# Kernel tuning notes

Hardware: AMD Instinct MI355X
Metric: run time of the kernel (lower is better)

## Reference

```python
import math
import jax, jax.numpy as jnp
from jax import lax
import numpy as np

D_MODEL = 1024
BATCH = 4
SEQ = 4096
DEPTH = 2

PLE_DIM = 256
HEAD_DIM = 64
ROPE_THETA = 10000.0
Q_BLOCK = 128
NEG = -1e30
BIG = 1e30
EPS = 1e-6
H_A = 8
W_A = H_A * HEAD_DIM
FORGET_BIAS_MEAN = 4.0
H_B = 8
G_B = 2
W_B = H_B * HEAD_DIM
KV_B = G_B * HEAD_DIM
L_CMP = 32
CMP_STRIDE = 16
CMP_HIDDEN = 256
L_SEL = 64
TOP_N = 16
SEL_Q_BLOCK = 64
WINDOW = 512
H_C = 4
DH_C = HEAD_DIM
W_C = H_C * 2 * DH_C
N_BRANCH = 3
SPLIT_SIZES = (W_A, W_A, W_A, H_A, W_A,
               W_B, KV_B, KV_B, KV_B, KV_B, KV_B, KV_B, 3 * H_B, W_B,
               2 * H_C * DH_C, 2 * H_C * DH_C, W_C, W_C,
               N_BRANCH * D_MODEL)
N_IN = sum(SPLIT_SIZES)


def rmsnorm(x, g):
    xf = x.astype(jnp.float32)
    y = xf * lax.rsqrt(jnp.mean(xf * xf, axis=-1, keepdims=True) + EPS)
    return (y * g.astype(jnp.float32)).astype(x.dtype)


def rope(t, positions):
    half = t.shape[-1] // 2
    inv_freq = ROPE_THETA ** (-jnp.arange(half, dtype=jnp.float32) / half)
    ang = positions.astype(jnp.float32)[:, :, None, None] * inv_freq
    cos, sin = jnp.cos(ang), jnp.sin(ang)
    tf = t.astype(jnp.float32)
    t1, t2 = tf[..., :half], tf[..., half:]
    return jnp.concatenate([t1 * cos - t2 * sin, t2 * cos + t1 * sin], axis=-1).astype(t.dtype)


def split_cols(proj):
    points = np.cumsum(np.array(SPLIT_SIZES))[:-1].tolist()
    return jnp.split(proj, points, axis=-1)


def forgetting_attention(q, k, v, logf):
    B, S, H, Dh = q.shape
    nb = S // Q_BLOCK
    scale = Dh ** -0.5
    c = jnp.cumsum(logf, axis=1)
    c_keys = c.transpose(0, 2, 1)
    q_blocks = q.reshape(B, nb, Q_BLOCK, H, Dh).transpose(1, 0, 2, 3, 4)
    c_blocks = c.reshape(B, nb, Q_BLOCK, H).transpose(1, 0, 3, 2)
    kpos = jnp.arange(S)

    def block(args):
        n, qi, ci = args
        s = jnp.einsum('bqhd,bkhd->bhqk', qi, k, preferred_element_type=jnp.float32) * scale
        s = s + ci[..., None] - c_keys[:, :, None, :]
        qpos = n * Q_BLOCK + jnp.arange(Q_BLOCK)
        mask = kpos[None, :] <= qpos[:, None]
        prob = jax.nn.softmax(jnp.where(mask, s, NEG), axis=-1)
        return jnp.einsum('bhqk,bkhd->bqhd', prob.astype(v.dtype), v)

    out = lax.map(block, (jnp.arange(nb), q_blocks, c_blocks))
    return out.transpose(1, 0, 2, 3, 4).reshape(B, S, H, Dh)


def compress_blocks(t, pe, w1, b1, w2):
    B, S, G, Dh = t.shape
    n_c = (S - L_CMP) // CMP_STRIDE + 1
    idx = jnp.arange(n_c)[:, None] * CMP_STRIDE + jnp.arange(L_CMP)[None, :]
    blocks = t[:, idx] + pe[None, None, :, None, :]
    flat = blocks.transpose(0, 1, 3, 2, 4).reshape(B, n_c, G, L_CMP * Dh)
    hid = jax.nn.silu(flat @ w1 + b1)
    return hid @ w2


def nsa_attention(q, q_rot, k_cmp, v_cmp, k_sel, v_sel, k_win, v_win, gates):
    B, S, H, Dh = q.shape
    G = k_sel.shape[2]
    hpg = H // G
    scale = Dh ** -0.5
    n_c = k_cmp.shape[1]
    n_sel = S // L_SEL
    top_n = min(TOP_N, n_sel)
    t = jnp.arange(S)

    qg = q.reshape(B, S, G, hpg, Dh)
    s_c = jnp.einsum('bsghd,bcgd->bghsc', qg, k_cmp, preferred_element_type=jnp.float32) * scale
    c_end = jnp.arange(n_c) * CMP_STRIDE + L_CMP - 1
    mask_c = c_end[None, :] <= t[:, None]
    p_c = jax.nn.softmax(jnp.where(mask_c, s_c, NEG), axis=-1) * mask_c
    o_cmp = jnp.einsum('bghsc,bcgd->bsghd', p_c.astype(v_cmp.dtype), v_cmp).reshape(B, S, H, Dh)

    c_start = jnp.arange(n_c) * CMP_STRIDE
    j_start = jnp.arange(n_sel) * L_SEL
    cover = ((c_start[:, None] < j_start[None, :] + L_SEL)
             & (c_start[:, None] + L_CMP > j_start[None, :])).astype(jnp.float32)
    imp = jnp.einsum('bghsc,cj->bgsj', p_c, cover)
    jj = jnp.arange(n_sel)[None, :]
    tb = (t // L_SEL)[:, None]
    valid = jj <= tb
    forced = (jj == 0) | (jj == tb) | (jj == tb - 1)
    score = jnp.where(forced, BIG, jnp.where(valid, imp, -BIG))
    _, sel_idx = lax.top_k(score, top_n)

    ks_blk = k_sel.reshape(B, n_sel, L_SEL, G, Dh).transpose(0, 3, 1, 2, 4)
    vs_blk = v_sel.reshape(B, n_sel, L_SEL, G, Dh).transpose(0, 3, 1, 2, 4)
    nqb = S // SEL_Q_BLOCK
    q_sb = q_rot.reshape(B, nqb, SEL_Q_BLOCK, G, hpg, Dh).transpose(1, 0, 3, 2, 4, 5)
    idx_sb = sel_idx.reshape(B, G, nqb, SEL_Q_BLOCK, top_n).transpose(2, 0, 1, 3, 4)
    bi = jnp.arange(B)[:, None, None, None]
    gi = jnp.arange(G)[None, :, None, None]

    def sel_block(args):
        n, qi, ii = args
        kg = ks_blk[bi, gi, ii]
        vg = vs_blk[bi, gi, ii]
        s = jnp.einsum('bgqhd,bgqnld->bghqnl', qi, kg, preferred_element_type=jnp.float32) * scale
        kpos = ii[..., None] * L_SEL + jnp.arange(L_SEL)
        qpos = n * SEL_Q_BLOCK + jnp.arange(SEL_Q_BLOCK)
        mask = kpos <= qpos[None, None, :, None, None]
        s = jnp.where(mask[:, :, None], s, NEG).reshape(B, G, hpg, SEL_Q_BLOCK, top_n * L_SEL)
        prob = jax.nn.softmax(s, axis=-1).reshape(B, G, hpg, SEL_Q_BLOCK, top_n, L_SEL)
        return jnp.einsum('bghqnl,bgqnld->bqghd', prob.astype(vg.dtype), vg)

    o_sel = lax.map(sel_block, (jnp.arange(nqb), q_sb, idx_sb))
    o_sel = o_sel.transpose(1, 0, 2, 3, 4, 5).reshape(B, S, H, Dh)

    kw_pad = jnp.pad(k_win, ((0, 0), (WINDOW, 0), (0, 0), (0, 0)))
    vw_pad = jnp.pad(v_win, ((0, 0), (WINDOW, 0), (0, 0), (0, 0)))
    nwb = S // Q_BLOCK
    q_wb = q_rot.reshape(B, nwb, Q_BLOCK, G, hpg, Dh).transpose(1, 0, 2, 3, 4, 5)
    ii_ = jnp.arange(Q_BLOCK)[:, None]
    jw = jnp.arange(Q_BLOCK + WINDOW)[None, :]
    band = (jw > ii_) & (jw <= ii_ + WINDOW)

    def win_block(args):
        n, qi = args
        kk = lax.dynamic_slice_in_dim(kw_pad, n * Q_BLOCK, Q_BLOCK + WINDOW, axis=1)
        vv = lax.dynamic_slice_in_dim(vw_pad, n * Q_BLOCK, Q_BLOCK + WINDOW, axis=1)
        s = jnp.einsum('bqghd,bkgd->bghqk', qi, kk, preferred_element_type=jnp.float32) * scale
        mask = band & (n * Q_BLOCK + jw - WINDOW >= 0)
        prob = jax.nn.softmax(jnp.where(mask, s, NEG), axis=-1)
        return jnp.einsum('bghqk,bkgd->bqghd', prob.astype(vv.dtype), vv)

    o_win = lax.map(win_block, (jnp.arange(nwb), q_wb))
    o_win = o_win.transpose(1, 0, 2, 3, 4, 5).reshape(B, S, H, Dh)

    return gates[..., 0:1] * o_cmp + gates[..., 1:2] * o_sel + gates[..., 2:3] * o_win


def differential_attention(q, k, v, lam, lam_init, subln_g):
    B, S, H, _, Dh = q.shape
    nb = S // Q_BLOCK
    scale = Dh ** -0.5
    q_blocks = q.reshape(B, nb, Q_BLOCK, H, 2, Dh).transpose(1, 0, 2, 3, 4, 5)
    kpos = jnp.arange(S)

    def block(args):
        n, qi = args
        s = jnp.einsum('bqhmd,bkhmd->bhmqk', qi, k, preferred_element_type=jnp.float32) * scale
        qpos = n * Q_BLOCK + jnp.arange(Q_BLOCK)
        mask = kpos[None, :] <= qpos[:, None]
        prob = jax.nn.softmax(jnp.where(mask, s, NEG), axis=-1)
        w = prob[:, :, 0] - lam * prob[:, :, 1]
        return jnp.einsum('bhqk,bkhe->bqhe', w.astype(v.dtype), v)

    out = lax.map(block, (jnp.arange(nb), q_blocks))
    out = out.transpose(1, 0, 2, 3, 4).reshape(B, S, H, 2 * Dh)
    return rmsnorm(out, subln_g) * (1.0 - lam_init)


def setup_inputs(seed: int = 0) -> dict:
    key = jax.random.key(seed)
    ks = jax.random.split(key, 24)
    f32 = jnp.float32

    def nrm(k, shape, scale):
        return jax.random.normal(k, shape, f32) * scale

    x = nrm(ks[0], (BATCH, SEQ, D_MODEL), 1.0)
    p = nrm(ks[1], (DEPTH, BATCH, SEQ, PLE_DIM), 1.0)
    offset = jax.random.randint(ks[2], (BATCH, 1), 0, 1024, dtype=jnp.int32)
    positions = offset + jnp.arange(SEQ, dtype=jnp.int32)[None, :]
    return {
        'x': x,
        'p': p,
        'positions': positions,
        'norm_g': 1.0 + nrm(ks[3], (DEPTH, D_MODEL), 0.02),
        'w_in': nrm(ks[4], (DEPTH, D_MODEL, N_IN), D_MODEL ** -0.5),
        'b_forget': FORGET_BIAS_MEAN + nrm(ks[5], (DEPTH, H_A), 0.5),
        'cmp_pe_k': nrm(ks[6], (DEPTH, L_CMP, HEAD_DIM), 0.1),
        'cmp_w1_k': nrm(ks[7], (DEPTH, L_CMP * HEAD_DIM, CMP_HIDDEN), (L_CMP * HEAD_DIM) ** -0.5),
        'cmp_b1_k': nrm(ks[8], (DEPTH, CMP_HIDDEN), 0.01),
        'cmp_w2_k': nrm(ks[9], (DEPTH, CMP_HIDDEN, HEAD_DIM), CMP_HIDDEN ** -0.5),
        'cmp_pe_v': nrm(ks[10], (DEPTH, L_CMP, HEAD_DIM), 0.1),
        'cmp_w1_v': nrm(ks[11], (DEPTH, L_CMP * HEAD_DIM, CMP_HIDDEN), (L_CMP * HEAD_DIM) ** -0.5),
        'cmp_b1_v': nrm(ks[12], (DEPTH, CMP_HIDDEN), 0.01),
        'cmp_w2_v': nrm(ks[13], (DEPTH, CMP_HIDDEN, HEAD_DIM), CMP_HIDDEN ** -0.5),
        'diff_lam': nrm(ks[14], (DEPTH, 4, DH_C), 0.1),
        'diff_subln_g': 1.0 + nrm(ks[15], (DEPTH, 2 * DH_C), 0.02),
        'w_br_a': nrm(ks[16], (DEPTH, W_A, D_MODEL), W_A ** -0.5),
        'w_br_b': nrm(ks[17], (DEPTH, W_B, D_MODEL), W_B ** -0.5),
        'w_br_c': nrm(ks[18], (DEPTH, W_C, D_MODEL), W_C ** -0.5),
        'w_out': nrm(ks[19], (DEPTH, D_MODEL, D_MODEL), D_MODEL ** -0.5),
        'w_ple': nrm(ks[20], (DEPTH, PLE_DIM, D_MODEL), PLE_DIM ** -0.5),
        'w_ple_gate': nrm(ks[21], (DEPTH, D_MODEL, D_MODEL), D_MODEL ** -0.5),
        'final_g': 1.0 + nrm(ks[22], (D_MODEL,), 0.02),
    }


def reference(x, p, positions, norm_g, w_in, b_forget, cmp_pe_k, cmp_w1_k, cmp_b1_k, cmp_w2_k,
              cmp_pe_v, cmp_w1_v, cmp_b1_v, cmp_w2_v, diff_lam, diff_subln_g,
              w_br_a, w_br_b, w_br_c, w_out, w_ple, w_ple_gate, final_g):
    B, S, D = x.shape
    for i in range(DEPTH):
        h = rmsnorm(x, norm_g[i])
        proj = jnp.einsum('bsd,dn->bsn', h, w_in[i])
        (qa, ka, va, fa, za,
         qb, kcb, vcb, ksb, vsb, kwb, vwb, gb, zb,
         qc, kc, vc, zc, mg) = split_cols(proj)

        logf = jax.nn.log_sigmoid(fa.astype(jnp.float32) + b_forget[i].astype(jnp.float32))
        ya = forgetting_attention(qa.reshape(B, S, H_A, HEAD_DIM), ka.reshape(B, S, H_A, HEAD_DIM),
                                  va.reshape(B, S, H_A, HEAD_DIM), logf)
        ya = ya.reshape(B, S, W_A) * jax.nn.silu(za)

# ... rest of the reference not shown
```

## Files before the change

kernel.hip:

```cpp
#include <hip/hip_runtime.h>
#include <hip/hip_cooperative_groups.h>
#include <cstdio>
#include <cstdint>

typedef unsigned short bf16;
typedef short bf16x8 __attribute__((ext_vector_type(8)));
typedef float f32x4 __attribute__((ext_vector_type(4)));
typedef float f32x16 __attribute__((ext_vector_type(16)));
typedef unsigned u32x4 __attribute__((ext_vector_type(4)));
typedef unsigned u32x2 __attribute__((ext_vector_type(2)));

constexpr int BATCH = 4, SEQ = 4096, DM = 1024, M = BATCH * SEQ, DEPTH = 2, NIN = 8992, NP = 6144;
constexpr float EPS = 1e-6f;
constexpr float LOG2E = 1.4426950408889634f;
constexpr float C2 = 0.125f * LOG2E;
constexpr size_t MiB = 1u << 20;
constexpr size_t OFF_CTL = 0;
constexpr size_t OFF_WIN = 1 * MiB, OFF_WMG = 13 * MiB, OFF_WBR = 19 * MiB, OFF_CW1 = 22 * MiB, OFF_CW2 = 24 * MiB, OFF_CB1 = 24 * MiB + 128 * 1024;
constexpr size_t OFF_WOUT = 25 * MiB, OFF_WPG = 29 * MiB, OFF_WPL = 33 * MiB;
constexpr size_t OFF_XB = 34 * MiB, OFF_ZA = 66 * MiB, OFF_ZB = 82 * MiB, OFF_ZC = 98 * MiB;
constexpr size_t OFF_COS = 114 * MiB, OFF_SIN = 116 * MiB, OFF_PB = 118 * MiB;
constexpr size_t OFF_LOGF = 134 * MiB, OFF_CF = 134 * MiB + 512 * 1024, OFF_GATES = 135 * MiB, OFF_SSP = 136 * MiB + 512 * 1024;
constexpr size_t OFF_KCMP = 136 * MiB + 768 * 1024, OFF_VCMP = 137 * MiB, OFF_SELM = 137 * MiB + 256 * 1024;
constexpr size_t OFF_QA = 139 * MiB, OFF_KA = 155 * MiB, OFF_VA = 171 * MiB, OFF_QB = 187 * MiB, OFF_QC = 203 * MiB, OFF_KC = 219 * MiB, OFF_VC = 235 * MiB;
// ... 2 lines not shown
constexpr size_t OFF_G = 139 * MiB  , OFF_T = 235 * MiB  , OFF_MERGED = OFF_T, OFF_X1B = 203 * MiB, OFF_U = 139 * MiB;
constexpr int CTL_LAM = 64;

__device__ __forceinline__ bf16 f2bf(float f) { unsigned u = __float_as_uint(f); return (bf16)((u + 0x7fffu + ((u >> 16) & 1u)) >> 16); }
__device__ __forceinline__ float bf2f(bf16 h) { return __uint_as_float(((unsigned)h) << 16); }
__device__ __forceinline__ unsigned pk2(float lo, float hi) { typedef float f2_ __attribute__((ext_vector_type(2))); typedef __bf16 b2_ __attribute__((ext_vector_type(2))); f2_ v = {lo, hi}; b2_ b = __builtin_convertvector(v, b2_); return __builtin_bit_cast(unsigned, b); }
__device__ __forceinline__ float sigmoidf_(float x) { return 1.f / (1.f + __expf(-x)); }
__device__ __forceinline__ float siluf_(float x) { return x / (1.f + __expf(-x)); }
__device__ __forceinline__ float logsigmoidf_(float x) { return x >= 0.f ? -log1pf(expf(-x)) : x - log1pf(expf(x)); }

__device__ __forceinline__ int ktile_off(int s, int d) { return (s >> 6) * 4096 + (d >> 3) * 512 + (s & 63) * 8 + (d & 7); }
__device__ __forceinline__ int vtile_off(int s, int d) { return (s >> 6) * 4096 + (d >> 5) * 2048 + ((s & 63) >> 4) * 512 + (s & 15) * 32 + (d & 31); }
__device__ __forceinline__ int v128_off(int s, int d) { return (s >> 6) * 8192 + (d >> 5) * 2048 + ((s & 63) >> 4) * 512 + (s & 15) * 32 + (d & 31); }

template <int W> __device__ __forceinline__ void store_bf(bf16* dst, const float* v) {
    if constexpr (W == 4) { u32x2 o; o.x = pk2(v[0], v[1]); o.y = pk2(v[2], v[3]); *(u32x2*)dst = o; }
    else { u32x4 o; o.x = pk2(v[0], v[1]); o.y = pk2(v[2], v[3]); o.z = pk2(v[4], v[5]); o.w = pk2(v[6], v[7]); *(u32x4*)dst = o; }
}

__device__ __forceinline__ int win_srccol(int n) {
    const int seg = n >> 6, j = n & 63; const int il = ((j & 1) << 5) + (j >> 1);
    if (seg < 8) return 0 + n;
    if (seg < 16) return 512 + (n - 512);
    if (seg < 24) return 1024 + (n - 1024);
    if (seg < 32) return 1544 + (n - 1536);
    if (seg < 40) return 2056 + (seg - 32) * 64 + il;
    if (seg < 42) return 2568 + (n - 2560);
    if (seg < 44) return 2696 + (n - 2688);
    if (seg < 46) return 2824 + (seg - 44) * 64 + il;
    if (seg < 48) return 3080 + (seg - 46) * 64 + il;
    if (seg < 50) return 2952 + (n - 3072);
    if (seg < 52) return 3208 + (n - 3200);
    if (seg < 60) return 3360 + (n - 3328);
    if (seg < 68) return 3872 + (seg - 60) * 64 + il;
    if (seg < 76) return 4384 + (seg - 68) * 64 + il;
    if (seg < 84) return 4896 + (n - 4864);
    if (seg < 92) return 5408 + (n - 5376);
    if (seg == 92) { if (j < 8) return 1536 + j; if (j < 32) return 3336 + (j - 8); return -1; }
    return -1;
}

enum { EPI_INPROJ = 0, EPI_GATE = 1, EPI_BR0 = 2, EPI_BR1 = 3, EPI_BR2 = 4, EPI_OUT = 5, EPI_U = 6, EPI_PLE = 7, EPI_GATE3 = 9, EPI_BR3 = 10 };
struct EpiCtx { unsigned char* ws; const float* bfg; const float* xin; float* X; int gi; };

__device__ __forceinline__ float row_rstd(const unsigned char* ws, int row) {
    const f32x4 sp = *(const f32x4*)(ws + OFF_SSP + (size_t)row * 16);
    return rsqrtf(((sp[0] + sp[1]) + (sp[2] + sp[3])) * (1.f / 1024.f) + EPS);
}

enum { T_QA = 0, T_KA, T_VA, T_ZA, T_QB, T_CB, T_KROPE, T_VSW, T_ZB, T_QC, T_KC, T_VC, T_ZC, T_SPECIAL };
__device__ __forceinline__ int inproj_type(int t) {
    return t < 2 ? T_QA : t < 4 ? T_KA : t < 6 ? T_VA : t < 8 ? T_ZA : t < 10 ? T_QB : t == 10 ? T_CB : t == 11 ? T_KROPE : t == 12 ? T_VSW : t < 15 ? T_ZB : t < 17 ? T_QC : t < 19 ? T_KC : t < 21 ? T_VC : t < 23 ? T_ZC : T_SPECIAL;
}
struct Pre { float rs; float a[8]; float b[8]; };
template <int KIND, int T> __device__ __forceinline__ void pre_load(const EpiCtx& E, int row, int col, Pre& p) {
    unsigned char* ws = E.ws; const size_t idx = (size_t)row * 1024 + col;
    if constexpr (KIND == EPI_INPROJ) {
        if constexpr (T == T_KROPE || T == T_QC || T == T_KC) { const int d = col & 63;
            const f32x4 c = *(const f32x4*)((const float*)(ws + OFF_COS) + (size_t)row * 32 + (d >> 1)), s = *(const f32x4*)((const float*)(ws + OFF_SIN) + (size_t)row * 32 + (d >> 1));
#pragma unroll
            for (int i = 0; i < 4; ++i) { p.a[i] = c[i]; p.b[i] = s[i]; } }
    } else if constexpr (KIND == EPI_GATE || KIND == EPI_GATE3) {
    } else if constexpr (KIND == EPI_BR3) {
        const u32x4 g = *(const u32x4*)((const bf16*)(ws + OFF_G) + (size_t)E.gi * M * 1024 + idx);
#pragma unroll
        for (int i = 0; i < 4; ++i) { p.a[2 * i] = __uint_as_float(g[i] << 16); p.a[2 * i + 1] = __uint_as_float(g[i] & 0xffff0000u); }
        if (E.gi > 0) { const u32x4 t = *(const u32x4*)((const bf16*)(ws + OFF_T) + idx);
#pragma unroll
            for (int i = 0; i < 4; ++i) { p.b[2 * i] = __uint_as_float(t[i] << 16); p.b[2 * i + 1] = __uint_as_float(t[i] & 0xffff0000u); } }
        else {
#pragma unroll
            for (int i = 0; i < 8; ++i) p.b[i] = 0.f; }
    } else if constexpr (KIND == EPI_BR0 || KIND == EPI_BR1 || KIND == EPI_BR2) {
        const u32x4 g = *(const u32x4*)((const bf16*)(ws + OFF_G) + idx);
#pragma unroll
        for (int i = 0; i < 4; ++i) { p.a[2 * i] = __uint_as_float(g[i] << 16); p.a[2 * i + 1] = __uint_as_float(g[i] & 0xffff0000u); }
        if constexpr (KIND != EPI_BR0) { const u32x4 t = *(const u32x4*)((const bf16*)(ws + OFF_T) + idx);
#pragma unroll
            for (int i = 0; i < 4; ++i) { p.b[2 * i] = __uint_as_float(t[i] << 16); p.b[2 * i + 1] = __uint_as_float(t[i] & 0xffff0000u); } }
    } else if constexpr (KIND == EPI_OUT) { const f32x4 t0 = *(const f32x4*)(E.xin + idx), t1 = *(const f32x4*)(E.xin + idx + 4);
#pragma unroll
        for (int i = 0; i < 4; ++i) { p.a[i] = t0[i]; p.a[4 + i] = t1[i]; }
    } else if constexpr (KIND == EPI_PLE) { const u32x4 t = *(const u32x4*)((const bf16*)(ws + OFF_X1B) + idx); const u32x4 u = *(const u32x4*)((const bf16*)(ws + OFF_U) + idx);
#pragma unroll
        for (int i = 0; i < 4; ++i) { p.a[2 * i] = __uint_as_float(t[i] << 16); p.a[2 * i + 1] = __uint_as_float(t[i] & 0xffff0000u); p.b[2 * i] = __uint_as_float(u[i] << 16); p.b[2 * i + 1] = __uint_as_float(u[i] & 0xffff0000u); }
    }
}
__device__ __forceinline__ void st_f32x8(float* dst, const float* v) { f32x4 a = {v[0], v[1], v[2], v[3]}, b = {v[4], v[5], v[6], v[7]}; *(f32x4*)dst = a; *(f32x4*)(dst + 4) = b; }
template <int KIND, int T> __device__ __forceinline__ void emit_fin(const EpiCtx& E, int row, int col, const float* a, const Pre& p) {
    constexpr int W = 8;
    unsigned char* ws = E.ws; const size_t idx = (size_t)row * 1024 + col;
    float v[W];
    if constexpr (KIND == EPI_INPROJ) {
        const float rs = p.rs;
#pragma unroll
        for (int i = 0; i < W; ++i) v[i] = a[i] * rs;
        const int b = row >> 12, s = row & 4095;
        if constexpr (T == T_KROPE || T == T_QC || T == T_KC) {
#pragma unroll
            for (int j = 0; j < 4; ++j) { const float c = p.a[j], sn = p.b[j], x1 = v[2 * j], x2 = v[2 * j + 1]; v[2 * j] = x1 * c - x2 * sn; v[2 * j + 1] = x2 * c + x1 * sn; } }
        if constexpr (T == T_QA) { const int cc = col, h = cc >> 6, d = cc & 63;
#pragma unroll
            for (int i = 0; i < W; ++i) v[i] *= C2;
            store_bf<W>((bf16*)(ws + OFF_QA) + ((size_t)(b * 8 + h) * 4096 + s) * 64 + d, v);
        } else if constexpr (T == T_KA) { const int cc = col - 512, h = cc >> 6, d = cc & 63;
            store_bf<W>((bf16*)(ws + OFF_KA) + (size_t)(b * 8 + h) * 262144 + ktile_off(s, d), v);
        } else if constexpr (T == T_VA) { const int cc = col - 1024, h = cc >> 6, d = cc & 63;
            store_bf<W>((bf16*)(ws + OFF_VA) + (size_t)(b * 8 + h) * 262144 + vtile_off(s, d), v);
        } else if constexpr (T == T_ZA || T == T_ZB || T == T_ZC) { const int cc = col - (T == T_ZA ? 1536 : T == T_ZB ? 3328 : 5376);
#pragma unroll
            for (int i = 0; i < W; ++i) v[i] = siluf_(v[i]);
            store_bf<W>((bf16*)(ws + (T == T_ZA ? OFF_ZA : T == T_ZB ? OFF_ZB : OFF_ZC)) + (size_t)row * 512 + cc, v);
        } else if constexpr (T == T_QB) { const int cc = col - 2048, h = cc >> 6, d = cc & 63;
#pragma unroll
            for (int i = 0; i < W; ++i) v[i] *= C2;
            store_bf<W>((bf16*)(ws + OFF_QB) + ((size_t)(b * 8 + h) * 4096 + s) * 64 + d, v);
        } else if constexpr (T == T_CB) { const int cc = col - 2560, g = (cc >> 6) & 1, d = cc & 63;
            store_bf<W>((bf16*)(ws + (cc < 128 ? OFF_KCB : OFF_VCB)) + ((size_t)(b * 2 + g) * 4096 + s) * 64 + d, v);
        } else if constexpr (T == T_KROPE) { const int cc = col - 2816, g = (cc >> 6) & 1, d = cc & 63;
            store_bf<W>((bf16*)(ws + (cc < 128 ? OFF_KSEL : OFF_KWIN)) + (size_t)(b * 2 + g) * 262144 + ktile_off(s, d), v);
        } else if constexpr (T == T_VSW) { const int cc = col - 3072, g = (cc >> 6) & 1, d = cc & 63;
            store_bf<W>((bf16*)(ws + (cc < 128 ? OFF_VSEL : OFF_VWIN)) + (size_t)(b * 2 + g) * 262144 + vtile_off(s, d), v);
        } else if constexpr (T == T_QC) { const int cc = col - 3840, h = cc >> 6, d = cc & 63;
#pragma unroll
            for (int i = 0; i < W; ++i) v[i] *= C2;
            store_bf<W>((bf16*)(ws + OFF_QC) + ((size_t)(b * 8 + h) * 4096 + s) * 64 + d, v);
        } else if constexpr (T == T_KC) { const int cc = col - 4352, h = cc >> 6, d = cc & 63;
            store_bf<W>((bf16*)(ws + OFF_KC) + (size_t)(b * 8 + h) * 262144 + ktile_off(s, d), v);
        } else if constexpr (T == T_VC) { const int cc = col - 4864, hc = cc >> 7, d = cc & 127;
            store_bf<W>((bf16*)(ws + OFF_VC) + (size_t)(b * 4 + hc) * 524288 + v128_off(s, d), v);
        } else { const int cc = col - 5888;
            if (cc < 8) { float* o = (float*)(ws + OFF_LOGF) + (size_t)row * 8 + cc;
#pragma unroll
                for (int i = 0; i < W; ++i) o[i] = logsigmoidf_(v[i] + E.bfg[cc + i]) * LOG2E;
            } else if (cc < 32) { float* o = (float*)(ws + OFF_GATES) + (size_t)row * 24 + (cc - 8);
#pragma unroll
                for (int i = 0; i < W; ++i) o[i] = sigmoidf_(v[i]);
            }
        }
    } else if constexpr (KIND == EPI_GATE3) {
#pragma unroll
        for (int i = 0; i < W; ++i) v[i] = sigmoidf_(a[i] * p.rs);
        store_bf<W>((bf16*)(ws + OFF_G) + (size_t)E.gi * M * 1024 + idx, v);
    } else if constexpr (KIND == EPI_BR3) {
#pragma unroll
        for (int i = 0; i < W; ++i) v[i] = p.a[i] * a[i] + p.b[i];
        store_bf<W>((bf16*)(ws + OFF_T) + idx, v);
    } else if constexpr (KIND == EPI_GATE) {
#pragma unroll
        for (int i = 0; i < W; ++i) v[i] = sigmoidf_(a[i] * p.rs);
        store_bf<W>((bf16*)(ws + OFF_G) + idx, v);
    } else if constexpr (KIND == EPI_BR0 || KIND == EPI_BR1 || KIND == EPI_BR2) {
#pragma unroll
        for (int i = 0; i < W; ++i) { v[i] = p.a[i] * a[i]; if (KIND != EPI_BR0) v[i] += p.b[i]; }
        if constexpr (KIND == EPI_BR2) store_bf<W>((bf16*)(ws + OFF_MERGED) + idx, v);
        else store_bf<W>((bf16*)(ws + OFF_T) + idx, v);
    } else if constexpr (KIND == EPI_OUT) {
#pragma unroll
        for (int i = 0; i < W; ++i) v[i] = p.a[i] + a[i];
        store_bf<W>((bf16*)(ws + OFF_X1B) + idx, v);
    } else if constexpr (KIND == EPI_U) {
        store_bf<W>((bf16*)(ws + OFF_U) + idx, a);
    } else if constexpr (KIND == EPI_PLE) {
#pragma unroll
        for (int i = 0; i < W; ++i) v[i] = p.a[i] + sigmoidf_(a[i]) * p.b[i];
        st_f32x8(E.X + idx, v);
        store_bf<W>((bf16*)(ws + OFF_XB) + idx, v);
    }
}

__device__ __forceinline__ void d_xprep(int vb, int vt, const float* x, unsigned char* ws) {
    const int row = vb * 4 + (vt >> 6), lane = vt & 63;
    const f32x4* xr = (const f32x4*)(x + (size_t)row * 1024) + lane; float ss = 0.f;
    bf16* o = (bf16*)(ws + OFF_XB) + (size_t)row * 1024;
#pragma unroll
    for (int j = 0; j < 4; ++j) { const f32x4 v = xr[64 * j]; ss += (v[0] * v[0] + v[1] * v[1]) + (v[2] * v[2] + v[3] * v[3]); float t[4] = {v[0], v[1], v[2], v[3]}; store_bf<4>(o + 256 * j + 4 * lane, t); }
#pragma unroll
    for (int of = 1; of < 64; of <<= 1) ss += __shfl_xor(ss, of);
    if (lane == 0) { f32x4 s = {ss, 0.f, 0.f, 0.f}; *(f32x4*)(ws + OFF_SSP + (size_t)row * 16) = s; }
}
__device__ __forceinline__ void d_sumsq(int vb, int vt, const float* x, unsigned char* ws) {
    const int row = vb * 4 + (vt >> 6), lane = vt & 63;
    const f32x4* xr = (const f32x4*)(x + (size_t)row * 1024) + lane; float ss = 0.f;
#pragma unroll
    for (int j = 0; j < 4; ++j) { const f32x4 v = xr[64 * j]; ss += (v[0] * v[0] + v[1] * v[1]) + (v[2] * v[2] + v[3] * v[3]); }
#pragma unroll
    for (int of = 1; of < 64; of <<= 1) ss += __shfl_xor(ss, of);
    if (lane == 0) { f32x4 s = {ss, 0.f, 0.f, 0.f}; *(f32x4*)(ws + OFF_SSP + (size_t)row * 16) = s; }
}
__device__ __forceinline__ void d_rope_table(int vb, int vt, const int* pos, unsigned char* ws) {
    const int idx = vb * 256 + vt, row = idx >> 5, i = idx & 31;
    const float inv = exp2f(-(float)i * (13.287712379549449f / 32.f));
    const float ang = (float)pos[row] * inv;
    float s, c; sincosf(ang, &s, &c);
    ((float*)(ws + OFF_COS))[idx] = c; ((float*)(ws + OFF_SIN))[idx] = s;
}
__device__ __forceinline__ void d_pconv(int vb, int vt, const float* p, unsigned char* ws) {
    const size_t i = ((size_t)vb * 256 + vt) * 4;
    const f32x4 v = *(const f32x4*)(p + i); float t[4] = {v[0], v[1], v[2], v[3]}; store_bf<4>((bf16*)(ws + OFF_PB) + i, t);
}
constexpr size_t OFF_CBPART = OFF_CTL + 65536;
__device__ __forceinline__ void d_cb1_part(int u, int vt, const float* pe_k, const float* w1_k, const float* pe_v, const float* w1_v, unsigned char* ws) {
    const int kv = u >> 4, kc = u & 15, j = vt;
    const float* pe = (kv ? pe_v : pe_k) + 128 * kc; const float* w1 = (kv ? w1_v : w1_k) + (size_t)(128 * kc) * 256 + j;
    float acc = 0.f;
#pragma unroll 16
    for (int k = 0; k < 128; ++k) acc += pe[k] * w1[(size_t)k * 256];
    ((float*)(ws + OFF_CBPART))[(kv * 16 + kc) * 256 + j] = acc;
}
__device__ __forceinline__ void d_cb1_sum(int vt, const float* b1_k, const float* b1_v, unsigned char* ws) {
    const int kv = vt >> 8, j = vt & 255; float acc = (kv ? b1_v : b1_k)[j];
#pragma unroll
    for (int kc = 0; kc < 16; ++kc) acc += ((const float*)(ws + OFF_CBPART))[(kv * 16 + kc) * 256 + j];
    ((float*)(ws + OFF_CB1))[kv * 256 + j] = acc;
}
__device__ __forceinline__ void d_lam(int vt, const float* dl, unsigned char* ws, int l) {
    if (vt == 0) { float s1 = 0.f, s2 = 0.f; for (int i = 0; i < 64; ++i) { s1 += dl[i] * dl[64 + i]; s2 += dl[128 + i] * dl[192 + i]; }
        const float li = 0.8f - 0.6f * expf(-0.3f * (float)l); ((float*)(ws + OFF_CTL))[CTL_LAM + l] = expf(s1) - expf(s2) + li; }
}
__device__ __forceinline__ void d_final(int vb, int vt, float* X, const float* g) {
    const int row = vb * 4 + (vt >> 6), lane = vt & 63;
    f32x4* xr = (f32x4*)(X + (size_t)row * 1024) + lane; f32x4 v[4]; float ss = 0.f;
#pragma unroll
    for (int j = 0; j < 4; ++j) { v[j] = xr[64 * j]; ss += (v[j][0] * v[j][0] + v[j][1] * v[j][1]) + (v[j][2] * v[j][2] + v[j][3] * v[j][3]); }
#pragma unroll
    for (int of = 1; of < 64; of <<= 1) ss += __shfl_xor(ss, of);
    const float rs = rsqrtf(ss * (1.f / 1024.f) + EPS);
#pragma unroll
    for (int j = 0; j < 4; ++j) { const f32x4 gg = *((const f32x4*)g + 64 * j + lane); xr[64 * j] = v[j] * rs * gg; }
}


namespace pg8 {
#define PG8_LAS __attribute__((address_space(3)))
typedef unsigned short bf16_t;
typedef short bf16x8 __attribute__((ext_vector_type(8)));
typedef float f32x4 __attribute__((ext_vector_type(4)));
typedef unsigned u32x4 __attribute__((ext_vector_type(4)));
constexpr int BM = 256, BK = 64, HALF = 128, HTB = HALF * BK * 2  , STAGE_BYTES = 8 * HTB, NXCD = 8, WGM = 8;

__host__ __device__ __forceinline__ int lds_byte(int r, int c) { const int st = (r >> 4) * 2 + (c >> 5), rr = r & 15, cc = c & 31, ob = rr * 64 + cc * 2; return st * 1024 + (ob ^ (((ob >> 9) & 1) << 5)); }
// ... 92 lines not shown
            } else {
            PG8_LDB(B0, 0, 0); PG8_SCHED; PG8_LDA(At, 0, 0); PG8_STAGE(PG8_SA(1, 1), a1 + hstep, voffA);
            PG8_WAIT_L(8); PG8_BAR; PG8_WAIT_L(0); PG8_MMA(0, 0, At, B0); PG8_BAR; PG8_SCHED;
            PG8_LDB(B1, 0, 1); PG8_STAGE(PG8_SB(0, 0), b2, voffB);
            PG8_BAR; PG8_WAIT_L(0); PG8_MMA(0, 1, At, B1); PG8_BAR;
            PG8_LDA(At, 0, 1); PG8_STAGE(PG8_SA(0, 0), a2, voffA);
            PG8_BAR; PG8_WAIT_L(0); PG8_MMA(1, 0, At, B0); PG8_BAR; PG8_SCHED;
            PG8_STAGE(PG8_SB(0, 1), b2 + hstep, voffB);
            PG8_WAIT_V(6); PG8_BAR; PG8_MMA(1, 1, At, B1); PG8_BAR;
            PG8_LDB(B0, 1, 0); PG8_SCHED; PG8_LDA(At, 1, 0); PG8_STAGE(PG8_SA(0, 1), a2 + hstep, voffA);
            PG8_WAIT_L(8); PG8_BAR; PG8_WAIT_L(0); PG8_MMA(0, 0, At, B0); PG8_BAR; PG8_SCHED;
            PG8_LDB(B1, 1, 1); PG8_STAGE(PG8_SB(1, 0), b3, voffB);
            PG8_BAR; PG8_WAIT_L(0); PG8_MMA(0, 1, At, B1); PG8_BAR;
            PG8_LDA(At, 1, 1); PG8_STAGE(PG8_SA(1, 0), a3, voffA);
            PG8_BAR; PG8_WAIT_L(0); PG8_MMA(1, 0, At, B0); PG8_BAR; PG8_SCHED;
            PG8_STAGE(PG8_SB(1, 1), b3 + hstep, voffB);
            PG8_WAIT_V(6); PG8_BAR; PG8_MMA(1, 1, At, B1); PG8_BAR;
            }
        }
        if constexpr (ALIGN_EPI) { if (wr == 0) PG8_BAR; }
        if constexpr (!Epi::AFTER_DRAIN) { E(acc, cur, wr, wc, fr, fq); S.done(cur); }
        if (!has_next) break;
#pragma unroll
        for (int a = 0; a < 2; ++a)
#pragma unroll
            for (int b = 0; b < 2; ++b)
#pragma unroll
                for (int m = 0; m < 4; ++m)
#pragma unroll
                    for (int n = 0; n < 2; ++n) acc[a][b][m][n] = (f32x4){0.f, 0.f, 0.f, 0.f};
        cur = nxt; cA = nA; cB = nB; ++ui;
        if constexpr (ALIGN_EPI) { if (wr == 1) PG8_BAR; }
    }
    PG8_WAIT_V(0);
    if constexpr (!ALIGN_EPI) { if (wr == 0) PG8_BAR; }
    PG8_BAR;
    if constexpr (Epi::AFTER_DRAIN) { E.fused(acc, cur, wr, wc, fr, fq, lds, wid, lane); S.done(cur); }
#undef PG8_SA
#undef PG8_SB
#undef PG8_STAGE
#undef PG8_LDA
#undef PG8_LDB
#undef PG8_MMA
#undef PG8_WAIT_V
#undef PG8_WAIT_L
#undef PG8_BAR
#undef PG8_SCHED
}
}

template <int KIND> struct EpiFast {
    static constexpr bool PERM = true, AFTER_DRAIN = false;
    EpiCtx E;
    template <int T, int AI, int MH> __device__ __forceinline__ void grp(const pg8::f32x4 (&acc)[2][2][4][2], int row0, int col0, const float (&rs)[2][4]) const {
        Pre p00, p01, p10, p11;
        p00.rs = p01.rs = rs[AI][2 * MH]; p10.rs = p11.rs = rs[AI][2 * MH + 1];
        const int r0 = row0 + AI * 128 + (2 * MH) * 16, r1 = r0 + 16;
        if constexpr (KIND == EPI_PLE) {
            pre_load<KIND, T>(E, r0, col0, p00); pre_load<KIND, T>(E, r0, col0 + 128, p01);
            { const pg8::f32x4 v0 = acc[AI][0][2 * MH][0], v1 = acc[AI][0][2 * MH][1]; float v[8] = {v0[0], v0[1], v0[2], v0[3], v1[0], v1[1], v1[2], v1[3]}; emit_fin<KIND, T>(E, r0, col0, v, p00); }
            { const pg8::f32x4 v0 = acc[AI][1][2 * MH][0], v1 = acc[AI][1][2 * MH][1]; float v[8] = {v0[0], v0[1], v0[2], v0[3], v1[0], v1[1], v1[2], v1[3]}; emit_fin<KIND, T>(E, r0, col0 + 128, v, p01); }
            asm volatile("" ::: "memory");
            pre_load<KIND, T>(E, r1, col0, p10); pre_load<KIND, T>(E, r1, col0 + 128, p11);
            { const pg8::f32x4 v0 = acc[AI][0][2 * MH + 1][0], v1 = acc[AI][0][2 * MH + 1][1]; float v[8] = {v0[0], v0[1], v0[2], v0[3], v1[0], v1[1], v1[2], v1[3]}; emit_fin<KIND, T>(E, r1, col0, v, p10); }
            { const pg8::f32x4 v0 = acc[AI][1][2 * MH + 1][0], v1 = acc[AI][1][2 * MH + 1][1]; float v[8] = {v0[0], v0[1], v0[2], v0[3], v1[0], v1[1], v1[2], v1[3]}; emit_fin<KIND, T>(E, r1, col0 + 128, v, p11); }
            asm volatile("" ::: "memory");
            return;
        }
        pre_load<KIND, T>(E, r0, col0, p00); pre_load<KIND, T>(E, r0, col0 + 128, p01); pre_load<KIND, T>(E, r1, col0, p10); pre_load<KIND, T>(E, r1, col0 + 128, p11);
        { const pg8::f32x4 v0 = acc[AI][0][2 * MH][0], v1 = acc[AI][0][2 * MH][1]; float v[8] = {v0[0], v0[1], v0[2], v0[3], v1[0], v1[1], v1[2], v1[3]}; emit_fin<KIND, T>(E, r0, col0, v, p00); }
        { const pg8::f32x4 v0 = acc[AI][1][2 * MH][0], v1 = acc[AI][1][2 * MH][1]; float v[8] = {v0[0], v0[1], v0[2], v0[3], v1[0], v1[1], v1[2], v1[3]}; emit_fin<KIND, T>(E, r0, col0 + 128, v, p01); }
        { const pg8::f32x4 v0 = acc[AI][0][2 * MH + 1][0], v1 = acc[AI][0][2 * MH + 1][1]; float v[8] = {v0[0], v0[1], v0[2], v0[3], v1[0], v1[1], v1[2], v1[3]}; emit_fin<KIND, T>(E, r1, col0, v, p10); }
        { const pg8::f32x4 v0 = acc[AI][1][2 * MH + 1][0], v1 = acc[AI][1][2 * MH + 1][1]; float v[8] = {v0[0], v0[1], v0[2], v0[3], v1[0], v1[1], v1[2], v1[3]}; emit_fin<KIND, T>(E, r1, col0 + 128, v, p11); }
        asm volatile("" ::: "memory");
    }
    template <int T> __device__ __forceinline__ void run(const pg8::f32x4 (&acc)[2][2][4][2], int row0, int col0) const {
        float rs[2][4];
        if constexpr (KIND == EPI_INPROJ || KIND == EPI_GATE || KIND == EPI_GATE3) {
#pragma unroll
            for (int ai = 0; ai < 2; ++ai)
#pragma unroll
                for (int m = 0; m < 4; ++m) rs[ai][m] = row_rstd(E.ws, row0 + ai * 128 + m * 16);
        } else {
#pragma unroll
            for (int ai = 0; ai < 2; ++ai)
#pragma unroll
                for (int m = 0; m < 4; ++m) rs[ai][m] = 1.f; }
        grp<T, 0, 0>(acc, row0, col0, rs); grp<T, 0, 1>(acc, row0, col0, rs); grp<T, 1, 0>(acc, row0, col0, rs); grp<T, 1, 1>(acc, row0, col0, rs);
    }
    __device__ __forceinline__ void operator()(const pg8::f32x4 (&acc)[2][2][4][2], const pg8::Unit& u, int wr, int wc, int fr, int fq) const {
        const int row0 = u.pm * 256 + wr * 64 + fr, col0 = u.pn * 256 + wc * 32 + 8 * fq;
        if constexpr (KIND == EPI_INPROJ) {
            switch (inproj_type(u.pn)) {
                case T_QA: run<T_QA>(acc, row0, col0); break;
                case T_KA: run<T_KA>(acc, row0, col0); break;
                case T_VA: run<T_VA>(acc, row0, col0); break;
                case T_ZA: run<T_ZA>(acc, row0, col0); break;
                case T_QB: run<T_QB>(acc, row0, col0); break;
                case T_CB: run<T_CB>(acc, row0, col0); break;
                case T_KROPE: run<T_KROPE>(acc, row0, col0); break;
                case T_VSW: run<T_VSW>(acc, row0, col0); break;
                case T_ZB: run<T_ZB>(acc, row0, col0); break;
                case T_QC: run<T_QC>(acc, row0, col0); break;
                case T_KC: run<T_KC>(acc, row0, col0); break;
                case T_VC: run<T_VC>(acc, row0, col0); break;
                case T_ZC: run<T_ZC>(acc, row0, col0); break;
                default: run<T_SPECIAL>(acc, row0, col0); break;
            }
        } else if constexpr (KIND == EPI_GATE3 || KIND == EPI_BR3) {
            EpiFast<KIND> t = *this; t.E.gi = u.pn >> 2;
            t.template run<0>(acc, (u.pm & 63) * 256 + wr * 64 + fr, (u.pn & 3) * 256 + wc * 32 + 8 * fq);
        } else run<0>(acc, row0, col0);
    }
};
struct ChainOrder {
    int pm, pn4, rowmul;
    __device__ __forceinline__ void init(int G, int c, int rowmul_) { pg8::StaticOrder S0; S0.init(M, 1024, G, c); pg8::Unit u0; S0.next(0, u0); pm = u0.pm; pn4 = u0.pn; rowmul = rowmul_; }
    __device__ __forceinline__ bool next(int i, pg8::Unit& u) const { if (i >= 3) return false; u.pm = pm + 64 * i * rowmul; u.pn = 4 * i + pn4; return true; }
    __device__ __forceinline__ void a_ready(const pg8::Unit&) const {}
    __device__ __forceinline__ void done(const pg8::Unit&) const {}
};
#define FAST_GEMM(KIND, Aptr, Bptr, N_, K_, ALIGN) do { pg8::Gemm g_{(const pg8::bf16_t*)(Aptr), (const pg8::bf16_t*)(Bptr), M, (N_), (K_)}; pg8::StaticOrder S_; S_.init(M, (N_), (int)gridDim.x, (int)blockIdx.x); \
        EpiFast<KIND> Ep_{E}; pg8::gemm_phase<EpiFast<KIND>, pg8::StaticOrder, ALIGN, true>((PG8_LAS unsigned char*)lds, g_, S_, Ep_); } while (0)

#define LAS __attribute__((address_space(3)))
typedef short s16x4 __attribute__((ext_vector_type(4)));
typedef short v4i16_t __attribute__((ext_vector_type(4)));
typedef LAS const char* lds_cptr;
constexpr int A_KRING = 0, A_VRING = 49152, A_CFRING = 98304, A_MISC = 104448;
constexpr int A_SLOT = 16384;
constexpr int A_IMP = A_MISC, A_SELM = A_MISC + 16384, A_UMASK = A_SELM + 512, A_SEQ = A_UMASK + 16, A_WQ = A_SEQ + 80;
__device__ __forceinline__ void glds16(const void* gsrc, unsigned lds_dst) { unsigned keep;
    asm volatile("s_mov_b32 %0, m0\n\ts_mov_b32 m0, %2\n\ts_nop 0\n\tglobal_load_lds_dwordx4 %1, off\n\ts_mov_b32 m0, %0" : "=&s"(keep) : "v"(gsrc), "s"(lds_dst) : "memory"); }
__device__ __forceinline__ void glds4(const void* gsrc, unsigned lds_dst) { unsigned keep;
    asm volatile("s_mov_b32 %0, m0\n\ts_mov_b32 m0, %2\n\ts_nop 0\n\tglobal_load_lds_dword %1, off\n\ts_mov_b32 m0, %0" : "=&s"(keep) : "v"(gsrc), "s"(lds_dst) : "memory"); }
#define A_WAIT_BAR(N) asm volatile("s_waitcnt vmcnt(" #N ") lgkmcnt(0)\n\ts_barrier" ::: "memory")
constexpr int LDS_QSLOT = 131072 + 128;
#define Q_TAKE(qn, qc) unsigned qn = 0u; if (tid == 0) qn = __hip_atomic_fetch_add((qc), 1u, __ATOMIC_RELAXED, __HIP_MEMORY_SCOPE_AGENT)
#define Q_PARK(qn) do { if (tid == 0) *(volatile LAS unsigned*)((LAS unsigned char*)lds + LDS_QSLOT) = qn; } while (0)
__device__ __forceinline__ s16x4 vtr(lds_cptr p) { return __builtin_bit_cast(s16x4, __builtin_amdgcn_ds_read_tr16_b64_v4i16((LAS v4i16_t*)p)); }
__device__ __forceinline__ unsigned cvtpk(float lo, float hi) { typedef float f2 __attribute__((ext_vector_type(2))); typedef __bf16 b2 __attribute__((ext_vector_type(2))); f2 v = {lo, hi}; b2 b = __builtin_convertvector(v, b2); return __builtin_bit_cast(unsigned, b); }
// ... 934 lines not shown
```

Before: 2.201 ms.

## Pre-normalize bf16 GEMM input, double-buffer epilogue loads, defer bf16 unpacking

```diff
diff --git a/kernel.hip b/kernel.hip
--- a/kernel.hip
+++ b/kernel.hip
@@ -78,45 +78,35 @@
 __device__ __forceinline__ int inproj_type(int t) {
     return t < 2 ? T_QA : t < 4 ? T_KA : t < 6 ? T_VA : t < 8 ? T_ZA : t < 10 ? T_QB : t == 10 ? T_CB : t == 11 ? T_KROPE : t == 12 ? T_VSW : t < 15 ? T_ZB : t < 17 ? T_QC : t < 19 ? T_KC : t < 21 ? T_VC : t < 23 ? T_ZC : T_SPECIAL;
 }
-struct Pre { float rs; float a[8]; float b[8]; };
+struct Pre { float rs; u32x4 ra, rb; f32x4 fa, fb; };
 template <int KIND, int T> __device__ __forceinline__ void pre_load(const EpiCtx& E, int row, int col, Pre& p) {
     unsigned char* ws = E.ws; const size_t idx = (size_t)row * 1024 + col;
     if constexpr (KIND == EPI_INPROJ) {
         if constexpr (T == T_KROPE || T == T_QC || T == T_KC) { const int d = col & 63;
-            const f32x4 c = *(const f32x4*)((const float*)(ws + OFF_COS) + (size_t)row * 32 + (d >> 1)), s = *(const f32x4*)((const float*)(ws + OFF_SIN) + (size_t)row * 32 + (d >> 1));
-#pragma unroll
-            for (int i = 0; i < 4; ++i) { p.a[i] = c[i]; p.b[i] = s[i]; } }
+            p.fa = *(const f32x4*)((const float*)(ws + OFF_COS) + (size_t)row * 32 + (d >> 1)); p.fb = *(const f32x4*)((const float*)(ws + OFF_SIN) + (size_t)row * 32 + (d >> 1)); }
     } else if constexpr (KIND == EPI_GATE || KIND == EPI_GATE3) {
     } else if constexpr (KIND == EPI_BR3) {
-        const u32x4 g = *(const u32x4*)((const bf16*)(ws + OFF_G) + (size_t)E.gi * M * 1024 + idx);
-#pragma unroll
-        for (int i = 0; i < 4; ++i) { p.a[2 * i] = __uint_as_float(g[i] << 16); p.a[2 * i + 1] = __uint_as_float(g[i] & 0xffff0000u); }
-        if (E.gi > 0) { const u32x4 t = *(const u32x4*)((const bf16*)(ws + OFF_T) + idx);
-#pragma unroll
-            for (int i = 0; i < 4; ++i) { p.b[2 * i] = __uint_as_float(t[i] << 16); p.b[2 * i + 1] = __uint_as_float(t[i] & 0xffff0000u); } }
-        else {
-#pragma unroll
-            for (int i = 0; i < 8; ++i) p.b[i] = 0.f; }
+        p.ra = *(const u32x4*)((const bf16*)(ws + OFF_G) + (size_t)E.gi * M * 1024 + idx);
+        if (E.gi > 0) p.rb = *(const u32x4*)((const bf16*)(ws + OFF_T) + idx); else p.rb = (u32x4){0u, 0u, 0u, 0u};
     } else if constexpr (KIND == EPI_BR0 || KIND == EPI_BR1 || KIND == EPI_BR2) {
-        const u32x4 g = *(const u32x4*)((const bf16*)(ws + OFF_G) + idx);
-#pragma unroll
-        for (int i = 0; i < 4; ++i) { p.a[2 * i] = __uint_as_float(g[i] << 16); p.a[2 * i + 1] = __uint_as_float(g[i] & 0xffff0000u); }
-        if constexpr (KIND != EPI_BR0) { const u32x4 t = *(const u32x4*)((const bf16*)(ws + OFF_T) + idx);
-#pragma unroll
-            for (int i = 0; i < 4; ++i) { p.b[2 * i] = __uint_as_float(t[i] << 16); p.b[2 * i + 1] = __uint_as_float(t[i] & 0xffff0000u); } }
-    } else if constexpr (KIND == EPI_OUT) { const f32x4 t0 = *(const f32x4*)(E.xin + idx), t1 = *(const f32x4*)(E.xin + idx + 4);
-#pragma unroll
-        for (int i = 0; i < 4; ++i) { p.a[i] = t0[i]; p.a[4 + i] = t1[i]; }
-    } else if constexpr (KIND == EPI_PLE) { const u32x4 t = *(const u32x4*)((const bf16*)(ws + OFF_X1B) + idx); const u32x4 u = *(const u32x4*)((const bf16*)(ws + OFF_U) + idx);
-#pragma unroll
-        for (int i = 0; i < 4; ++i) { p.a[2 * i] = __uint_as_float(t[i] << 16); p.a[2 * i + 1] = __uint_as_float(t[i] & 0xffff0000u); p.b[2 * i] = __uint_as_float(u[i] << 16); p.b[2 * i + 1] = __uint_as_float(u[i] & 0xffff0000u); }
+        p.ra = *(const u32x4*)((const bf16*)(ws + OFF_G) + idx);
+        if constexpr (KIND != EPI_BR0) p.rb = *(const u32x4*)((const bf16*)(ws + OFF_T) + idx); else p.rb = (u32x4){0u, 0u, 0u, 0u};
+    } else if constexpr (KIND == EPI_OUT) { p.fa = *(const f32x4*)(E.xin + idx); p.fb = *(const f32x4*)(E.xin + idx + 4);
+    } else if constexpr (KIND == EPI_PLE) { p.ra = *(const u32x4*)((const bf16*)(ws + OFF_X1B) + idx); p.rb = *(const u32x4*)((const bf16*)(ws + OFF_U) + idx);
     }
 }
 __device__ __forceinline__ void st_f32x8(float* dst, const float* v) { f32x4 a = {v[0], v[1], v[2], v[3]}, b = {v[4], v[5], v[6], v[7]}; *(f32x4*)dst = a; *(f32x4*)(dst + 4) = b; }
 template <int KIND, int T> __device__ __forceinline__ void emit_fin(const EpiCtx& E, int row, int col, const float* a, const Pre& p) {
     constexpr int W = 8;
     unsigned char* ws = E.ws; const size_t idx = (size_t)row * 1024 + col;
-    float v[W];
+    float v[W], pa[8], pb[8];
+    if constexpr (KIND == EPI_BR3 || KIND == EPI_BR0 || KIND == EPI_BR1 || KIND == EPI_BR2 || KIND == EPI_PLE) {
+#pragma unroll
+        for (int i = 0; i < 4; ++i) { pa[2 * i] = __uint_as_float(p.ra[i] << 16); pa[2 * i + 1] = __uint_as_float(p.ra[i] & 0xffff0000u); pb[2 * i] = __uint_as_float(p.rb[i] << 16); pb[2 * i + 1] = __uint_as_float(p.rb[i] & 0xffff0000u); }
+    } else {
+#pragma unroll
+        for (int i = 0; i < 4; ++i) { pa[i] = p.fa[i]; pa[4 + i] = p.fb[i]; pb[i] = p.fb[i]; pb[4 + i] = 0.f; }
+    }
     if constexpr (KIND == EPI_INPROJ) {
         const float rs = p.rs;
 #pragma unroll
@@ -124,7 +114,7 @@
         const int b = row >> 12, s = row & 4095;
         if constexpr (T == T_KROPE || T == T_QC || T == T_KC) {
 #pragma unroll
-            for (int j = 0; j < 4; ++j) { const float c = p.a[j], sn = p.b[j], x1 = v[2 * j], x2 = v[2 * j + 1]; v[2 * j] = x1 * c - x2 * sn; v[2 * j + 1] = x2 * c + x1 * sn; } }
+            for (int j = 0; j < 4; ++j) { const float c = pa[j], sn = pb[j], x1 = v[2 * j], x2 = v[2 * j + 1]; v[2 * j] = x1 * c - x2 * sn; v[2 * j + 1] = x2 * c + x1 * sn; } }
         if constexpr (T == T_QA) { const int cc = col, h = cc >> 6, d = cc & 63;
 #pragma unroll
             for (int i = 0; i < W; ++i) v[i] *= C2;
@@ -170,7 +160,7 @@
         store_bf<W>((bf16*)(ws + OFF_G) + (size_t)E.gi * M * 1024 + idx, v);
     } else if constexpr (KIND == EPI_BR3) {
 #pragma unroll
-        for (int i = 0; i < W; ++i) v[i] = p.a[i] * a[i] + p.b[i];
+        for (int i = 0; i < W; ++i) v[i] = pa[i] * a[i] + pb[i];
         store_bf<W>((bf16*)(ws + OFF_T) + idx, v);
     } else if constexpr (KIND == EPI_GATE) {
 #pragma unroll
@@ -178,20 +168,19 @@
         store_bf<W>((bf16*)(ws + OFF_G) + idx, v);
     } else if constexpr (KIND == EPI_BR0 || KIND == EPI_BR1 || KIND == EPI_BR2) {
 #pragma unroll
-        for (int i = 0; i < W; ++i) { v[i] = p.a[i] * a[i]; if (KIND != EPI_BR0) v[i] += p.b[i]; }
+        for (int i = 0; i < W; ++i) { v[i] = pa[i] * a[i]; if (KIND != EPI_BR0) v[i] += pb[i]; }
         if constexpr (KIND == EPI_BR2) store_bf<W>((bf16*)(ws + OFF_MERGED) + idx, v);
         else store_bf<W>((bf16*)(ws + OFF_T) + idx, v);
     } else if constexpr (KIND == EPI_OUT) {
 #pragma unroll
-        for (int i = 0; i < W; ++i) v[i] = p.a[i] + a[i];
+        for (int i = 0; i < W; ++i) v[i] = pa[i] + a[i];
         store_bf<W>((bf16*)(ws + OFF_X1B) + idx, v);
     } else if constexpr (KIND == EPI_U) {
         store_bf<W>((bf16*)(ws + OFF_U) + idx, a);
     } else if constexpr (KIND == EPI_PLE) {
 #pragma unroll
-        for (int i = 0; i < W; ++i) v[i] = p.a[i] + sigmoidf_(a[i]) * p.b[i];
+        for (int i = 0; i < W; ++i) v[i] = pa[i] + sigmoidf_(a[i]) * pb[i];
         st_f32x8(E.X + idx, v);
-        store_bf<W>((bf16*)(ws + OFF_XB) + idx, v);
     }
 }
 
@@ -199,20 +188,27 @@
     const int row = vb * 4 + (vt >> 6), lane = vt & 63;
     const f32x4* xr = (const f32x4*)(x + (size_t)row * 1024) + lane; float ss = 0.f;
     bf16* o = (bf16*)(ws + OFF_XB) + (size_t)row * 1024;
-#pragma unroll
-    for (int j = 0; j < 4; ++j) { const f32x4 v = xr[64 * j]; ss += (v[0] * v[0] + v[1] * v[1]) + (v[2] * v[2] + v[3] * v[3]); float t[4] = {v[0], v[1], v[2], v[3]}; store_bf<4>(o + 256 * j + 4 * lane, t); }
+    f32x4 v[4];
+#pragma unroll
+    for (int j = 0; j < 4; ++j) { v[j] = xr[64 * j]; ss += (v[j][0] * v[j][0] + v[j][1] * v[j][1]) + (v[j][2] * v[j][2] + v[j][3] * v[j][3]); }
 #pragma unroll
     for (int of = 1; of < 64; of <<= 1) ss += __shfl_xor(ss, of);
-    if (lane == 0) { f32x4 s = {ss, 0.f, 0.f, 0.f}; *(f32x4*)(ws + OFF_SSP + (size_t)row * 16) = s; }
+    const float rs = rsqrtf(ss * (1.f / 1024.f) + EPS);
+#pragma unroll
+    for (int j = 0; j < 4; ++j) { float t[4] = {v[j][0] * rs, v[j][1] * rs, v[j][2] * rs, v[j][3] * rs}; store_bf<4>(o + 256 * j + 4 * lane, t); }
 }
 __device__ __forceinline__ void d_sumsq(int vb, int vt, const float* x, unsigned char* ws) {
     const int row = vb * 4 + (vt >> 6), lane = vt & 63;
     const f32x4* xr = (const f32x4*)(x + (size_t)row * 1024) + lane; float ss = 0.f;
-#pragma unroll
-    for (int j = 0; j < 4; ++j) { const f32x4 v = xr[64 * j]; ss += (v[0] * v[0] + v[1] * v[1]) + (v[2] * v[2] + v[3] * v[3]); }
+    bf16* o = (bf16*)(ws + OFF_XB) + (size_t)row * 1024;
+    f32x4 v[4];
+#pragma unroll
+    for (int j = 0; j < 4; ++j) { v[j] = xr[64 * j]; ss += (v[j][0] * v[j][0] + v[j][1] * v[j][1]) + (v[j][2] * v[j][2] + v[j][3] * v[j][3]); }
 #pragma unroll
     for (int of = 1; of < 64; of <<= 1) ss += __shfl_xor(ss, of);
-    if (lane == 0) { f32x4 s = {ss, 0.f, 0.f, 0.f}; *(f32x4*)(ws + OFF_SSP + (size_t)row * 16) = s; }
+    const float rs = rsqrtf(ss * (1.f / 1024.f) + EPS);
+#pragma unroll
+    for (int j = 0; j < 4; ++j) { float t[4] = {v[j][0] * rs, v[j][1] * rs, v[j][2] * rs, v[j][3] * rs}; store_bf<4>(o + 256 * j + 4 * lane, t); }
 }
 __device__ __forceinline__ void d_rope_table(int vb, int vt, const int* pos, unsigned char* ws) {
     const int idx = vb * 256 + vt, row = idx >> 5, i = idx & 31;
@@ -411,41 +407,26 @@
 template <int KIND> struct EpiFast {
     static constexpr bool PERM = true, AFTER_DRAIN = false;
     EpiCtx E;
-    template <int T, int AI, int MH> __device__ __forceinline__ void grp(const pg8::f32x4 (&acc)[2][2][4][2], int row0, int col0, const float (&rs)[2][4]) const {
-        Pre p00, p01, p10, p11;
-        p00.rs = p01.rs = rs[AI][2 * MH]; p10.rs = p11.rs = rs[AI][2 * MH + 1];
+    template <int T, int AI, int MH> __device__ __forceinline__ void grp_load(int row0, int col0, Pre (&p)[4]) const {
         const int r0 = row0 + AI * 128 + (2 * MH) * 16, r1 = r0 + 16;
-        if constexpr (KIND == EPI_PLE) {
-            pre_load<KIND, T>(E, r0, col0, p00); pre_load<KIND, T>(E, r0, col0 + 128, p01);
-            { const pg8::f32x4 v0 = acc[AI][0][2 * MH][0], v1 = acc[AI][0][2 * MH][1]; float v[8] = {v0[0], v0[1], v0[2], v0[3], v1[0], v1[1], v1[2], v1[3]}; emit_fin<KIND, T>(E, r0, col0, v, p00); }
-            { const pg8::f32x4 v0 = acc[AI][1][2 * MH][0], v1 = acc[AI][1][2 * MH][1]; float v[8] = {v0[0], v0[1], v0[2], v0[3], v1[0], v1[1], v1[2], v1[3]}; emit_fin<KIND, T>(E, r0, col0 + 128, v, p01); }
-            asm volatile("" ::: "memory");
-            pre_load<KIND, T>(E, r1, col0, p10); pre_load<KIND, T>(E, r1, col0 + 128, p11);
-            { const pg8::f32x4 v0 = acc[AI][0][2 * MH + 1][0], v1 = acc[AI][0][2 * MH + 1][1]; float v[8] = {v0[0], v0[1], v0[2], v0[3], v1[0], v1[1], v1[2], v1[3]}; emit_fin<KIND, T>(E, r1, col0, v, p10); }
-            { const pg8::f32x4 v0 = acc[AI][1][2 * MH + 1][0], v1 = acc[AI][1][2 * MH + 1][1]; float v[8] = {v0[0], v0[1], v0[2], v0[3], v1[0], v1[1], v1[2], v1[3]}; emit_fin<KIND, T>(E, r1, col0 + 128, v, p11); }
-            asm volatile("" ::: "memory");
-            return;
-        }
-        pre_load<KIND, T>(E, r0, col0, p00); pre_load<KIND, T>(E, r0, col0 + 128, p01); pre_load<KIND, T>(E, r1, col0, p10); pre_load<KIND, T>(E, r1, col0 + 128, p11);
-        { const pg8::f32x4 v0 = acc[AI][0][2 * MH][0], v1 = acc[AI][0][2 * MH][1]; float v[8] = {v0[0], v0[1], v0[2], v0[3], v1[0], v1[1], v1[2], v1[3]}; emit_fin<KIND, T>(E, r0, col0, v, p00); }
-        { const pg8::f32x4 v0 = acc[AI][1][2 * MH][0], v1 = acc[AI][1][2 * MH][1]; float v[8] = {v0[0], v0[1], v0[2], v0[3], v1[0], v1[1], v1[2], v1[3]}; emit_fin<KIND, T>(E, r0, col0 + 128, v, p01); }
-        { const pg8::f32x4 v0 = acc[AI][0][2 * MH + 1][0], v1 = acc[AI][0][2 * MH + 1][1]; float v[8] = {v0[0], v0[1], v0[2], v0[3], v1[0], v1[1], v1[2], v1[3]}; emit_fin<KIND, T>(E, r1, col0, v, p10); }
-        { const pg8::f32x4 v0 = acc[AI][1][2 * MH + 1][0], v1 = acc[AI][1][2 * MH + 1][1]; float v[8] = {v0[0], v0[1], v0[2], v0[3], v1[0], v1[1], v1[2], v1[3]}; emit_fin<KIND, T>(E, r1, col0 + 128, v, p11); }
+        p[0].rs = p[1].rs = p[2].rs = p[3].rs = 1.f;
+        pre_load<KIND, T>(E, r0, col0, p[0]); pre_load<KIND, T>(E, r0, col0 + 128, p[1]); pre_load<KIND, T>(E, r1, col0, p[2]); pre_load<KIND, T>(E, r1, col0 + 128, p[3]);
         asm volatile("" ::: "memory");
     }
+    template <int T, int AI, int MH> __device__ __forceinline__ void grp_emit(const pg8::f32x4 (&acc)[2][2][4][2], int row0, int col0, const Pre (&p)[4]) const {
+        const int r0 = row0 + AI * 128 + (2 * MH) * 16, r1 = r0 + 16;
+        { const pg8::f32x4 v0 = acc[AI][0][2 * MH][0], v1 = acc[AI][0][2 * MH][1]; float v[8] = {v0[0], v0[1], v0[2], v0[3], v1[0], v1[1], v1[2], v1[3]}; emit_fin<KIND, T>(E, r0, col0, v, p[0]); }
+        { const pg8::f32x4 v0 = acc[AI][1][2 * MH][0], v1 = acc[AI][1][2 * MH][1]; float v[8] = {v0[0], v0[1], v0[2], v0[3], v1[0], v1[1], v1[2], v1[3]}; emit_fin<KIND, T>(E, r0, col0 + 128, v, p[1]); }
+        { const pg8::f32x4 v0 = acc[AI][0][2 * MH + 1][0], v1 = acc[AI][0][2 * MH + 1][1]; float v[8] = {v0[0], v0[1], v0[2], v0[3], v1[0], v1[1], v1[2], v1[3]}; emit_fin<KIND, T>(E, r1, col0, v, p[2]); }
+        { const pg8::f32x4 v0 = acc[AI][1][2 * MH + 1][0], v1 = acc[AI][1][2 * MH + 1][1]; float v[8] = {v0[0], v0[1], v0[2], v0[3], v1[0], v1[1], v1[2], v1[3]}; emit_fin<KIND, T>(E, r1, col0 + 128, v, p[3]); }
+        asm volatile("" ::: "memory");
+    }
     template <int T> __device__ __forceinline__ void run(const pg8::f32x4 (&acc)[2][2][4][2], int row0, int col0) const {
-        float rs[2][4];
-        if constexpr (KIND == EPI_INPROJ || KIND == EPI_GATE || KIND == EPI_GATE3) {
-#pragma unroll
-            for (int ai = 0; ai < 2; ++ai)
-#pragma unroll
-                for (int m = 0; m < 4; ++m) rs[ai][m] = row_rstd(E.ws, row0 + ai * 128 + m * 16);
-        } else {
-#pragma unroll
-            for (int ai = 0; ai < 2; ++ai)
-#pragma unroll
-                for (int m = 0; m < 4; ++m) rs[ai][m] = 1.f; }
-        grp<T, 0, 0>(acc, row0, col0, rs); grp<T, 0, 1>(acc, row0, col0, rs); grp<T, 1, 0>(acc, row0, col0, rs); grp<T, 1, 1>(acc, row0, col0, rs);
+        Pre pA[4], pB[4];
+        grp_load<T, 0, 0>(row0, col0, pA); grp_load<T, 0, 1>(row0, col0, pB);
+        grp_emit<T, 0, 0>(acc, row0, col0, pA); grp_load<T, 1, 0>(row0, col0, pA);
+        grp_emit<T, 0, 1>(acc, row0, col0, pB); grp_load<T, 1, 1>(row0, col0, pB);
+        grp_emit<T, 1, 0>(acc, row0, col0, pA); grp_emit<T, 1, 1>(acc, row0, col0, pB);
     }
     __device__ __forceinline__ void operator()(const pg8::f32x4 (&acc)[2][2][4][2], const pg8::Unit& u, int wr, int wc, int fr, int fq) const {
         const int row0 = u.pm * 256 + wr * 64 + fr, col0 = u.pn * 256 + wc * 32 + 8 * fq;
```

New measurement: 2.149 ms. 2.4% less time.
